# Kernel tuning notes

Measured on AMD Instinct MI355X. Metric: run time of the kernel, lower is better.

Reference implementation:

```python
"""Hybrid bidirectional encoder layer (parallel gated MLA + dilated sliding-window attention, ConvFFN channel mixer,
RMSNorm pre-norm with adaLN conditioning), applied with shared weights to two request groups.

Inputs:  x_prompt (BATCH, SEQ, D_MODEL), x_sample (DEC_BATCH, DEC_SEQ, D_MODEL),
         c_prompt (BATCH, D_MODEL), c_sample (DEC_BATCH, D_MODEL), weights (per-layer ones stacked on a leading DEPTH axis).
Outputs: (y_prompt (BATCH, SEQ, D_MODEL), y_sample (DEC_BATCH, DEC_SEQ, D_MODEL)).
"""
import jax, jax.numpy as jnp
from jax import lax
import numpy as np

D_MODEL = 1024
BATCH = 8
SEQ = 2048
DEPTH = 1
DEC_BATCH = 4
DEC_SEQ = 8192

MLA_HEADS = 16
QK_NOPE = 64
QK_ROPE = 32
V_DIM = 64
Q_LORA = 384
KV_LORA = 256
ROPE_THETA = 10000.0
DIL_CONFIGS = ((128, 1), (512, 4), (2048, 16))
DIL_HEADS_PER_GROUP = 4
DIL_HEADS = DIL_HEADS_PER_GROUP * len(DIL_CONFIGS)
DIL_HEAD_DIM = 64
D_FF = 2816
CONV_WIDTH = 3
Q_BLOCK = 128
EPS = 1e-6
IN_SPLITS = (Q_LORA, KV_LORA, QK_ROPE, 3 * DIL_HEADS * DIL_HEAD_DIM, D_MODEL, D_MODEL)
IN_COLS = Q_LORA + KV_LORA + QK_ROPE + 3 * DIL_HEADS * DIL_HEAD_DIM + 2 * D_MODEL


def rmsnorm(x, g):
    xf = x.astype(jnp.float32)
    y = xf * lax.rsqrt(jnp.mean(xf * xf, axis=-1, keepdims=True) + EPS)
    return (y * g.astype(jnp.float32)).astype(x.dtype)


def rope_cos_sin(seq_len):
    inv = ROPE_THETA ** (-jnp.arange(0, QK_ROPE, 2, dtype=jnp.float32) / QK_ROPE)
    ang = jnp.arange(seq_len, dtype=jnp.float32)[:, None] * inv[None, :]
    return jnp.cos(ang), jnp.sin(ang)


def apply_rope(x, cos, sin):
    cos = cos.astype(x.dtype)
    sin = sin.astype(x.dtype)
    x1, x2 = jnp.split(x, 2, axis=-1)
    return jnp.concatenate([x1 * cos - x2 * sin, x1 * sin + x2 * cos], axis=-1)


def mla_attention(q_nope, q_rope, k_nope, k_rope, v):
    B, S, H, _ = q_nope.shape
    nb = S // Q_BLOCK
    scale = (QK_NOPE + QK_ROPE) ** -0.5
    qn = q_nope.reshape(B, nb, Q_BLOCK, H, QK_NOPE).transpose(1, 0, 2, 3, 4)
    qr = q_rope.reshape(B, nb, Q_BLOCK, H, QK_ROPE).transpose(1, 0, 2, 3, 4)

    def block(args):
        qn_b, qr_b = args
        s = (jnp.einsum('bqhd,bkhd->bhqk', qn_b, k_nope)
             + jnp.einsum('bqhr,bkr->bhqk', qr_b, k_rope)).astype(jnp.float32) * scale
        p = jax.nn.softmax(s, axis=-1)
        return jnp.einsum('bhqk,bkhd->bqhd', p.astype(v.dtype), v)

    o = lax.map(block, (qn, qr))
    return o.transpose(1, 0, 2, 3, 4).reshape(B, S, H * V_DIM)


def dilated_group_attention(q, k, v, slopes, window, dilation):
    B, S, Hg, dh = q.shape
    n_side = (window // 2) // dilation
    pad = n_side * dilation
    offsets = jnp.arange(-n_side, n_side + 1) * dilation
    kp = jnp.pad(k, ((0, 0), (pad, pad), (0, 0), (0, 0)))
    vp = jnp.pad(v, ((0, 0), (pad, pad), (0, 0), (0, 0)))
    alibi = -slopes[:, None] * jnp.abs(offsets).astype(jnp.float32)[None, :]
    scale = dh ** -0.5
    nb = S // Q_BLOCK
    qb = q.reshape(B, nb, Q_BLOCK, Hg, dh).transpose(1, 0, 2, 3, 4)
    starts = jnp.arange(nb) * Q_BLOCK

    def block(args):
        q_b, t0 = args
        pos = t0 + jnp.arange(Q_BLOCK)[:, None] + offsets[None, :]
        valid = (pos >= 0) & (pos < S)
        idx = pos + pad
        k_g = jnp.take(kp, idx, axis=1)
        v_g = jnp.take(vp, idx, axis=1)
        s = jnp.einsum('bqhd,bqjhd->bhqj', q_b, k_g).astype(jnp.float32) * scale + alibi[None, :, None, :]
        s = jnp.where(valid[None, None], s, -jnp.inf)
        lse = jax.nn.logsumexp(s, axis=-1)
        p = jnp.exp(s - lse[..., None])
        o = jnp.einsum('bhqj,bqjhd->bqhd', p.astype(v.dtype), v_g)
        return o, lse.transpose(0, 2, 1)

    o, lse = lax.map(block, (qb, starts))
    o = o.transpose(1, 0, 2, 3, 4).reshape(B, S, Hg, dh)
    lse = lse.transpose(1, 0, 2, 3).reshape(B, S, Hg)
    return o, lse


def dwconv_centered(u, w, b):
    S = u.shape[1]
    half = CONV_WIDTH // 2
    up = jnp.pad(u, ((0, 0), (half, half), (0, 0)))
    out = b
    for j in range(CONV_WIDTH):
        out = out + up[:, j:j + S] * w[j]
    return out


def encoder_layer(x, c, ada_w, ada_b, norm1_g, w_in, q_norm_g, kv_norm_g, w_uq, w_ukv,
                  p_a, p_b, w_out, norm2_g, w_up, conv_w, conv_b, w_down):
    B, S, D = x.shape
    mod = jnp.einsum('bd,de->be', jax.nn.silu(c), ada_w) + ada_b
    sh1, sc1, gt1, sh2, sc2, gt2 = jnp.split(mod, 6, axis=-1)

    h = rmsnorm(x, norm1_g) * (1 + sc1[:, None]) + sh1[:, None]
    z = jnp.einsum('bsd,de->bse', h, w_in)
    cuts = list(np.cumsum(IN_SPLITS)[:-1])
    c_q, c_kv, k_r, qkv_d, gate_a, gate_b = jnp.split(z, cuts, axis=-1)

    q = jnp.einsum('bsr,re->bse', rmsnorm(c_q, q_norm_g), w_uq).reshape(B, S, MLA_HEADS, QK_NOPE + QK_ROPE)
    q_nope, q_rope = q[..., :QK_NOPE], q[..., QK_NOPE:]
    kv = jnp.einsum('bsr,re->bse', rmsnorm(c_kv, kv_norm_g), w_ukv).reshape(B, S, MLA_HEADS, QK_NOPE + V_DIM)
    k_nope, v_a = kv[..., :QK_NOPE], kv[..., QK_NOPE:]
    cos, sin = rope_cos_sin(S)
    q_rope = apply_rope(q_rope, cos[:, None, :], sin[:, None, :])
    k_rope = apply_rope(k_r, cos, sin)
    o_a = mla_attention(q_nope, q_rope, k_nope, k_rope, v_a)

    qkv = qkv_d.reshape(B, S, 3, DIL_HEADS, DIL_HEAD_DIM)
    slopes = 2.0 ** (-8.0 * jnp.arange(1, DIL_HEADS + 1, dtype=jnp.float32) / DIL_HEADS)
    outs, lses = [], []
    for g, (window, dilation) in enumerate(DIL_CONFIGS):
        hs = slice(g * DIL_HEADS_PER_GROUP, (g + 1) * DIL_HEADS_PER_GROUP)
        o_g, lse_g = dilated_group_attention(qkv[:, :, 0, hs], qkv[:, :, 1, hs], qkv[:, :, 2, hs],
                                             slopes[hs], window, dilation)
        outs.append(o_g)
        lses.append(lse_g)
    wts = jax.nn.softmax(jnp.stack(lses, axis=0), axis=0)
    o_b = jnp.sum(wts[..., None].astype(x.dtype) * jnp.stack(outs, axis=0), axis=0)
    o_b = o_b.reshape(B, S, DIL_HEADS_PER_GROUP * DIL_HEAD_DIM)

    g_a = jax.nn.sigmoid(gate_a.astype(jnp.float32)).astype(x.dtype)
    g_b = jax.nn.sigmoid(gate_b.astype(jnp.float32)).astype(x.dtype)
    merged = g_a * jnp.einsum('bse,ed->bsd', o_a, p_a) + g_b * jnp.einsum('bse,ed->bsd', o_b, p_b)
    x = x + gt1[:, None] * jnp.einsum('bsd,de->bse', merged, w_out)

    h2 = rmsnorm(x, norm2_g) * (1 + sc2[:, None]) + sh2[:, None]
    up = jnp.einsum('bsd,df->bsf', h2, w_up)
    u, gv = jnp.split(up, 2, axis=-1)
    u = dwconv_centered(u, conv_w, conv_b)
    ff = jnp.einsum('bsf,fd->bsd', jax.nn.gelu(u) * gv, w_down)
    x = x + gt2[:, None] * ff
    return x


def setup_inputs(seed: int = 0) -> dict:
    key = jax.random.key(seed)
    ks = jax.random.split(key, 24)
    f32 = jnp.float32

    def nrm(k, shape, fan_in):
        return jax.random.normal(k, shape, f32) * (fan_in ** -0.5)

    def gain(k, shape):
        return 1.0 + 0.05 * jax.random.normal(k, shape, f32)

    L = DEPTH
    return {
        'x_prompt': jax.random.normal(ks[0], (BATCH, SEQ, D_MODEL), f32),
        'x_sample': jax.random.normal(ks[1], (DEC_BATCH, DEC_SEQ, D_MODEL), f32),
        'c_prompt': jax.random.normal(ks[2], (BATCH, D_MODEL), f32),
        'c_sample': jax.random.normal(ks[3], (DEC_BATCH, D_MODEL), f32),
        'ada_w': nrm(ks[4], (L, D_MODEL, 6 * D_MODEL), D_MODEL),
        'ada_b': 0.02 * jax.random.normal(ks[5], (L, 6 * D_MODEL), f32),
        'norm1_g': gain(ks[6], (L, D_MODEL)),
        'w_in': nrm(ks[7], (L, D_MODEL, IN_COLS), D_MODEL),
        'q_norm_g': gain(ks[8], (L, Q_LORA)),
        'kv_norm_g': gain(ks[9], (L, KV_LORA)),
        'w_uq': nrm(ks[10], (L, Q_LORA, MLA_HEADS * (QK_NOPE + QK_ROPE)), Q_LORA),
        'w_ukv': nrm(ks[11], (L, KV_LORA, MLA_HEADS * (QK_NOPE + V_DIM)), KV_LORA),
        'p_a': nrm(ks[12], (L, MLA_HEADS * V_DIM, D_MODEL), MLA_HEADS * V_DIM),
        'p_b': nrm(ks[13], (L, DIL_HEADS_PER_GROUP * DIL_HEAD_DIM, D_MODEL), DIL_HEADS_PER_GROUP * DIL_HEAD_DIM),
        'w_out': nrm(ks[14], (L, D_MODEL, D_MODEL), D_MODEL),
        'norm2_g': gain(ks[15], (L, D_MODEL)),
        'w_up': nrm(ks[16], (L, D_MODEL, 2 * D_FF), D_MODEL),
        'conv_w': nrm(ks[17], (L, CONV_WIDTH, D_FF), CONV_WIDTH),
        'conv_b': 0.02 * jax.random.normal(ks[18], (L, D_FF), f32),
        'w_down': nrm(ks[19], (L, D_FF, D_MODEL), D_FF),
        'normf_g': gain(ks[20], (D_MODEL,)),
    }


def reference(x_prompt, x_sample, c_prompt, c_sample, ada_w, ada_b, norm1_g, w_in, q_norm_g, kv_norm_g,
              w_uq, w_ukv, p_a, p_b, w_out, norm2_g, w_up, conv_w, conv_b, w_down, normf_g):
    def trunk(x, c):
        for l in range(DEPTH):
            x = encoder_layer(x, c, ada_w[l], ada_b[l], norm1_g[l], w_in[l], q_norm_g[l], kv_norm_g[l],
                              w_uq[l], w_ukv[l], p_a[l], p_b[l], w_out[l], norm2_g[l], w_up[l],
                              conv_w[l], conv_b[l], w_down[l])
        return rmsnorm(x, normf_g)

    y_prompt = trunk(x_prompt, c_prompt)
    y_sample = trunk(x_sample, c_sample)
    return (y_prompt, y_sample)
```

## Files before the change

kernel.hip:

```cpp
#include <hip/hip_runtime.h>
#include <hip/hip_cooperative_groups.h>
#include <cstdio>
#include <cstdint>
namespace cg = cooperative_groups;

#ifndef MEGA
#define MEGA 1
#endif

#define LAS __attribute__((address_space(3)))
typedef unsigned short bf16_t;
typedef short bf16x8 __attribute__((ext_vector_type(8)));
typedef short s16x4 __attribute__((ext_vector_type(4)));
typedef float f32x2 __attribute__((ext_vector_type(2)));
typedef float f32x4 __attribute__((ext_vector_type(4)));
typedef float f32x16 __attribute__((ext_vector_type(16)));
typedef unsigned u32x2 __attribute__((ext_vector_type(2)));
typedef unsigned u32x4 __attribute__((ext_vector_type(4)));

constexpr int D = 1024, CH = 16384, NCHUNK = 3, ZLD = 5120, NUP = 5632, DFF = 2816;

constexpr float EPS = 1e-6f, LOG2E = 1.4426950408889634f, LN2 = 0.6931471805599453f;
constexpr float QSCALE = 0.10206207261596577f * LOG2E;
constexpr float DSCALE = 0.125f * LOG2E;

constexpr size_t MiB = 1u << 20;
constexpr size_t WS_WIN = 2 * MiB, WS_WUQ = 12 * MiB, WS_WUKV = 14 * MiB, WS_PA = 15 * MiB, WS_PB = 17 * MiB, WS_WOUT = 18 * MiB,
                 WS_WUP = 20 * MiB, WS_WDOWN = 31 * MiB;
constexpr size_t WS_MOD = 37 * MiB, WS_ROPE = 38 * MiB  , WS_RSTD = 39 * MiB + 512 * 1024;
constexpr size_t WS_H = 40 * MiB, WS_Z = 72 * MiB, WS_Q = 232 * MiB, WS_KF = 280 * MiB, WS_V = 328 * MiB, WS_OA = 360 * MiB, WS_OB = 392 * MiB,
                 WS_OG = 400 * MiB, WS_LSE = 448 * MiB, WS_T = 232 * MiB, WS_MERGED = 296 * MiB, WS_UP = 72 * MiB, WS_ACT = 248 * MiB, WS_END = 449 * MiB;

constexpr int LDS_BYTES = 147456;

__device__ __forceinline__ unsigned cvt_pk_bf16(float lo, float hi) { unsigned r; asm volatile("v_cvt_pk_bf16_f32 %0, %1, %2" : "=v"(r) : "v"(lo), "v"(hi)); return r; }
__device__ __forceinline__ float bf2f(unsigned short b) { return __uint_as_float((unsigned)b << 16); }
__device__ __forceinline__ float bflo(unsigned w) { return __uint_as_float(w << 16); }
__device__ __forceinline__ float bfhi(unsigned w) { return __uint_as_float(w & 0xffff0000u); }
__device__ __forceinline__ float wave_sum(float v) {
#pragma unroll
    for (int o = 1; o < 64; o <<= 1) v += __shfl_xor(v, o);
    return v;
}
__device__ __forceinline__ float swap_max(float m) { auto rr = __builtin_amdgcn_permlane32_swap(__float_as_uint(m), __float_as_uint(m), false, false); return fmaxf(__uint_as_float(rr[0]), __uint_as_float(rr[1])); }
__device__ __forceinline__ float swap_add(float m) { auto rr = __builtin_amdgcn_permlane32_swap(__float_as_uint(m), __float_as_uint(m), false, false); return __uint_as_float(rr[0]) + __uint_as_float(rr[1]); }
__device__ __forceinline__ s16x4 vtr(LAS const unsigned char* p) { return __builtin_bit_cast(s16x4, __builtin_amdgcn_ds_read_tr16_b64_v4i16((LAS s16x4*)p)); }
__device__ __forceinline__ float sigmoidf_(float x) { return __builtin_amdgcn_rcpf(1.0f + __builtin_amdgcn_exp2f(-x * LOG2E)); }

struct ChunkP { const float* x; float* out; int S, Sshift, nseq, seqbase; };

namespace pg8 {
constexpr int BM = 256, BK = 64, HALF = 128, HTB = HALF * BK * 2, STAGE_BYTES = 8 * HTB, NXCD = 8, WGM = 8;
__host__ __device__ __forceinline__ int lds_byte(int r, int c) { const int st = (r >> 4) * 2 + (c >> 5), rr = r & 15, cc = c & 31, ob = rr * 64 + cc * 2; return st * 1024 + (ob ^ (((ob >> 9) & 1) << 5)); }
__host__ __device__ __forceinline__ void stage_rc(int b, int& R, int& C) { const int st = b / 1024, sb = b % 1024, swz = sb ^ (((sb >> 9) & 1) << 5); R = (st >> 1) * 16 + swz / 64; C = (st & 1) * 32 + (swz % 64) / 2; }
__host__ __device__ __forceinline__ int perm32(int rho) { const int n = rho >> 4, i = rho & 15; return 8 * (i >> 2) + 4 * n + (i & 3); }
struct Unit { int pm, pn; };
struct Gemm { const bf16_t* A; const bf16_t* Bt; int M, N, K, lda; };
struct StaticOrder {
    int nM, nN, nwg, G, c;
    __device__ void init(int M, int N, int G_, int c_) { nM = M / BM; nN = N / BM; nwg = nM * nN; G = G_; c = c_; }
    __device__ bool next(int i, Unit& u) const {
        const long L = (long)i * G + c; if (L >= nwg) return false;
        int wgid = (int)L; { const int q = nwg / NXCD, r = nwg % NXCD, xcd = wgid % NXCD, off = wgid / NXCD; wgid = (xcd < r ? xcd * (q + 1) : r * (q + 1) + (xcd - r) * q) + off; }
        const int nig = WGM * nN, gid = wgid / nig, fm = gid * WGM, gsz = (nM - fm) < WGM ? (nM - fm) : WGM;
// ... 175 lines not shown
            for (int m = 0; m < 4; ++m) { const int row = row0 + ai * HALF + m * 16;
#pragma unroll
                for (int bj = 0; bj < 2; ++bj) { const int col = col0 + bj * HALF; const u32x4 gw = *(const u32x4*)(Z + (size_t)row * ZLD + 4096 + col);
                    const u32x4 tw = *(const u32x4*)(T + (size_t)row * D + col); f32x4 v0 = {bflo(tw.x), bfhi(tw.x), bflo(tw.y), bfhi(tw.y)}, v1 = {bflo(tw.z), bfhi(tw.z), bflo(tw.w), bfhi(tw.w)};
                    const f32x4 a0 = acc[ai][bj][m][0], a1 = acc[ai][bj][m][1];
                    v0[0] += a0[0] * bflo(gw.x); v0[1] += a0[1] * bfhi(gw.x); v0[2] += a0[2] * bflo(gw.y); v0[3] += a0[3] * bfhi(gw.y);
                    v1[0] += a1[0] * bflo(gw.z); v1[1] += a1[1] * bfhi(gw.z); v1[2] += a1[2] * bflo(gw.w); v1[3] += a1[3] * bfhi(gw.w);
                    *(u32x4*)(O + (size_t)row * D + col) = pack8(v0, v1); }
                asm volatile("" ::: "memory"); }
    }
};
struct EpiResid {
    const float* base; float* out; const float* mod; int goff, Sshift, seqbase; int mode; bf16_t* x1;
    __device__ __forceinline__ void operator()(EPI_ARGS) const {
        const int row0 = u.pm * BM + wr * 64 + fr, col0 = u.pn * BM + wc * 32 + 8 * fq;
        const float* gt = mod + (size_t)(seqbase + ((u.pm * BM) >> Sshift)) * 6144 + goff + col0;
        f32x4 g[2][2];
#pragma unroll
        for (int bj = 0; bj < 2; ++bj) { g[bj][0] = *(const f32x4*)(gt + bj * HALF); g[bj][1] = *(const f32x4*)(gt + bj * HALF + 4); }
#pragma unroll
        for (int ai = 0; ai < 2; ++ai)
#pragma unroll
            for (int m = 0; m < 4; ++m) { const size_t off = (size_t)(row0 + ai * HALF + m * 16) * D + col0;
#pragma unroll
                for (int bj = 0; bj < 2; ++bj) {
                    if (mode == 0) { const f32x4 b0 = *(const f32x4*)(base + off + bj * HALF), b1 = *(const f32x4*)(base + off + bj * HALF + 4);
                        *(u32x4*)(x1 + off + bj * HALF) = pack8(b0 + g[bj][0] * acc[ai][bj][m][0], b1 + g[bj][1] * acc[ai][bj][m][1]); }
                    else { const u32x4 w = *(const u32x4*)(x1 + off + bj * HALF); const f32x4 b0 = {bflo(w.x), bfhi(w.x), bflo(w.y), bfhi(w.y)}, b1 = {bflo(w.z), bfhi(w.z), bflo(w.w), bfhi(w.w)};
                        *(u32x4*)(x1 + off + bj * HALF) = pack8(b0 + g[bj][0] * acc[ai][bj][m][0], b1 + g[bj][1] * acc[ai][bj][m][1]); } }
                if (m & 1) asm volatile("" ::: "memory"); }
    }
};

struct EpiAny {
    int kind;
    bf16_t* O; int ldc; int sig_pn;
    bf16_t* Q; bf16_t* KF; bf16_t* V; const float* rstd; const float* rope; int S, Sshift;
    bf16_t* T; const bf16_t* Z;
    const float* base; float* out; const float* mod; int goff, seqbase; int rmode; bf16_t* x1;
    __device__ __forceinline__ void operator()(EPI_ARGS) const {
        if (kind == 0) { EpiStore e{O, ldc, sig_pn}; e(acc, u, wr, wc, fr, fq); }
        else if (kind == 1) { EpiQ e{Q, rstd, rope, S, Sshift}; e(acc, u, wr, wc, fr, fq); }
        else if (kind == 2) { EpiKV e{KF, V, rstd, S, Sshift}; e(acc, u, wr, wc, fr, fq); }
        else if (kind == 3) { EpiGateA e{T, Z}; e(acc, u, wr, wc, fr, fq); }
        else if (kind == 4) { EpiGateB e{T, Z, O}; e(acc, u, wr, wc, fr, fq); }
        else { EpiResid e{base, out, mod, goff, Sshift, seqbase, rmode, x1}; e(acc, u, wr, wc, fr, fq); }
    }
};
}

__device__ const float ROPE_INV[16] = {1.000000000e+00f, 5.623413324e-01f, 3.162277639e-01f, 1.778279394e-01f, 1.000000015e-01f, 5.623413250e-02f, 3.162277490e-02f, 1.778279431e-02f,
                                       9.999999776e-03f, 5.623413250e-03f, 3.162277630e-03f, 1.778279431e-03f, 1.000000047e-03f, 5.623413017e-04f, 3.162277571e-04f, 1.778279402e-04f};
__device__ __forceinline__ int perm_rope(int i) { return i < 16 ? 2 * i : 2 * (i - 16) + 1; }
__device__ __forceinline__ int rowmap(int kind, int n) {
    if (kind == 1) return n < 640 ? n : (n < 672 ? 640 + perm_rope(n - 640) : n + 96);
    if (kind == 2) { const int h = n / 96, c = n - h * 96; return c < 64 ? n : h * 96 + 64 + perm_rope(c - 64); }
    if (kind == 3) { const int h = n >> 7, c = n & 127; return c < 64 ? h * 64 + c : 1024 + h * 64 + (c - 64); }
    return n;
}
__device__ __forceinline__ void transpose_item(const float* W, int K, int N, bf16_t* WT, int kind, const float* ks, LAS float* scr, int item, int lane) {
    const int nblk = N / 32, kb = item / nblk, nb = item - kb * nblk, k0 = 64 * kb, n0 = 32 * nb;
#pragma unroll 8
    for (int i = 0; i < 32; ++i) { const int kk = 2 * i + (lane >> 5); float w = W[(size_t)(k0 + kk) * N + n0 + (lane & 31)]; if (ks) w *= ks[k0 + kk]; scr[kk * 33 + (lane & 31)] = w; }
    asm volatile("s_waitcnt lgkmcnt(0)" ::: "memory");
    const int c = lane & 7;
#pragma unroll
    for (int j = 0; j < 4; ++j) { const int n = (lane >> 3) + 8 * j; const LAS float* s = scr + (8 * c) * 33 + n;
        u32x4 o; o.x = cvt_pk_bf16(s[0 * 33], s[1 * 33]); o.y = cvt_pk_bf16(s[2 * 33], s[3 * 33]); o.z = cvt_pk_bf16(s[4 * 33], s[5 * 33]); o.w = cvt_pk_bf16(s[6 * 33], s[7 * 33]);
        *(u32x4*)(WT + (size_t)rowmap(kind, n0 + n) * K + k0 + 8 * c) = o; }
    asm volatile("s_waitcnt lgkmcnt(0)" ::: "memory");
}

__device__ __forceinline__ void norm_mod_row(const float* xrow, bf16_t* orow, const float* g, const float* sc, const float* sh, int lane) {
    const f32x4* xr = (const f32x4*)xrow + lane; f32x4 v[4]; float s = 0.f;
#pragma unroll
    for (int j = 0; j < 4; ++j) { v[j] = xr[64 * j]; s += (v[j].x * v[j].x + v[j].y * v[j].y) + (v[j].z * v[j].z + v[j].w * v[j].w); }
    const float rstd = 1.0f / sqrtf(wave_sum(s) * (1.f / D) + EPS);
    u32x2* o8 = (u32x2*)orow + lane;
#pragma unroll
    for (int j = 0; j < 4; ++j) { const f32x4 gg = ((const f32x4*)g)[lane + 64 * j], ss = ((const f32x4*)sc)[lane + 64 * j], hh = ((const f32x4*)sh)[lane + 64 * j];
        const f32x4 o = v[j] * rstd * gg * (ss + 1.0f) + hh; u32x2 w; w.x = cvt_pk_bf16(o.x, o.y); w.y = cvt_pk_bf16(o.z, o.w); o8[64 * j] = w; }
}
__device__ __forceinline__ void norm_mod_row16(const bf16_t* xrow, bf16_t* orow, const float* g, const float* sc, const float* sh, int lane) {
    const u32x2* xr = (const u32x2*)xrow + lane; f32x4 v[4]; float s = 0.f;
#pragma unroll
    for (int j = 0; j < 4; ++j) { const u32x2 w = xr[64 * j]; v[j] = (f32x4){bflo(w.x), bfhi(w.x), bflo(w.y), bfhi(w.y)}; s += (v[j].x * v[j].x + v[j].y * v[j].y) + (v[j].z * v[j].z + v[j].w * v[j].w); }
    const float rstd = 1.0f / sqrtf(wave_sum(s) * (1.f / D) + EPS);
    u32x2* o8 = (u32x2*)orow + lane;
#pragma unroll
    for (int j = 0; j < 4; ++j) { const f32x4 gg = ((const f32x4*)g)[lane + 64 * j], ss = ((const f32x4*)sc)[lane + 64 * j], hh = ((const f32x4*)sh)[lane + 64 * j];
// ... 226 lines not shown
        if (old + 1u == (gen + 1u) * nloc) {
            __builtin_amdgcn_fence(__ATOMIC_RELEASE, "agent");
            asm volatile("s_waitcnt vmcnt(0)" ::: "memory");
            const unsigned og = xb_add(&bar[XB_TOP], 1u);
            const unsigned tg = og / nx;
            if (og + 1u == (tg + 1u) * nx) xb_add(&bar[XB_TOPGEN], 1u);
            else XB_SPIN(xb_ld(&bar[XB_TOPGEN]) == tg, bar);
            __builtin_amdgcn_fence(__ATOMIC_ACQUIRE, "agent");
            xb_add(&bar[XB_XGEN(b.x)], 1u);
            asm volatile("s_waitcnt vmcnt(0)" ::: "memory");
        } else {
            XB_SPIN(xb_ld(&bar[XB_XGEN(b.x)]) == gen, bar);
            __builtin_amdgcn_fence(__ATOMIC_ACQUIRE, "agent");
            asm volatile("s_waitcnt vmcnt(0)" ::: "memory");
        }
    }
    __syncthreads();
}

constexpr int SPC = 13, NSTEP = 1 + SPC * NCHUNK + 1;
struct Args { const float* in[21]; float* out; unsigned char* ws; int ph_lo, ph_hi; };

__global__ void __launch_bounds__(512, 2) fwd_kernel(Args args) {
    extern __shared__ __attribute__((aligned(16))) unsigned char lds_raw[];
    LAS unsigned char* lds = (LAS unsigned char*)lds_raw;
    const int wave0 = __builtin_amdgcn_readfirstlane(threadIdx.x >> 6);
#if MEGA
    volatile LAS unsigned* bst = (volatile LAS unsigned*)(lds + LDS_BYTES - 16);
    if (threadIdx.x < 2) bst[threadIdx.x] = 0u;
    __syncthreads();
    XcdBarrier xbar = xcd_barrier_post((unsigned*)args.ws + 4096, bst, (int)threadIdx.x);
#endif
    for (int ph = args.ph_lo; ph < args.ph_hi; ++ph) {
    int tid_l = wave0 * 64 + (int)__builtin_amdgcn_mbcnt_hi(~0u, __builtin_amdgcn_mbcnt_lo(~0u, 0u)); asm volatile("" : "+v"(tid_l));
    unsigned char* ws = args.ws; asm volatile("" : "+s"(ws));
    const int tid = tid_l, lane = tid & 63; const int wave = wave0;
    const int G = gridDim.x, bx = blockIdx.x; const int vcu = (G % 8 == 0) ? (bx % 8) * (G / 8) + bx / 8 : bx;
    const int gw = vcu * 8 + wave, NGW = G * 8;
    bf16_t* Win_t = (bf16_t*)(ws + WS_WIN); bf16_t* Wuq_t = (bf16_t*)(ws + WS_WUQ); bf16_t* Wukv_t = (bf16_t*)(ws + WS_WUKV); bf16_t* Pa_t = (bf16_t*)(ws + WS_PA);
    bf16_t* Pb_t = (bf16_t*)(ws + WS_PB); bf16_t* Wout_t = (bf16_t*)(ws + WS_WOUT); bf16_t* Wup_t = (bf16_t*)(ws + WS_WUP); bf16_t* Wdown_t = (bf16_t*)(ws + WS_WDOWN);
    float* MOD = (float*)(ws + WS_MOD); float* ROPE = (float*)(ws + WS_ROPE); float* RSTD = (float*)(ws + WS_RSTD);
    bf16_t* Hb = (bf16_t*)(ws + WS_H); bf16_t* Zb = (bf16_t*)(ws + WS_Z); bf16_t* Qb = (bf16_t*)(ws + WS_Q); bf16_t* KFb = (bf16_t*)(ws + WS_KF); bf16_t* Vb = (bf16_t*)(ws + WS_V);
    bf16_t* OAb = (bf16_t*)(ws + WS_OA); bf16_t* OBb = (bf16_t*)(ws + WS_OB); float* OGb = (float*)(ws + WS_OG); float* LSEb = (float*)(ws + WS_LSE);
    bf16_t* Tb = (bf16_t*)(ws + WS_T); bf16_t* MGb = (bf16_t*)(ws + WS_MERGED); bf16_t* X1b = (bf16_t*)(ws + WS_OA); bf16_t* UPb = (bf16_t*)(ws + WS_UP); bf16_t* ACTb = (bf16_t*)(ws + WS_ACT);
    bool sync_after = true;
        if (ph == 0) {
            if (bx < 96) {
                LAS float* sl = (LAS float*)lds;
                LAS float* part = (LAS float*)(lds + 49152);
                for (int idx = tid; idx < 12 * 1024; idx += 512) { const int b = idx >> 10, d = idx & 1023; const float c = b < 8 ? args.in[2][b * 1024 + d] : args.in[3][(b - 8) * 1024 + d];
                    sl[d * 12 + b] = c / (1.0f + __expf(-c)); }
                __syncthreads();
                const int e = bx * 64 + lane; float acc[12];
#pragma unroll
                for (int b = 0; b < 12; ++b) acc[b] = 0.f;
                const float* wp = args.in[4] + (size_t)(wave * 128) * 6144 + e;
#pragma unroll 8
                for (int d = 0; d < 128; ++d) { const float w = wp[(size_t)d * 6144]; const LAS f32x4* s4 = (const LAS f32x4*)(sl + (wave * 128 + d) * 12);
                    const f32x4 a = s4[0], b4 = s4[1], c4 = s4[2];
                    acc[0] += a.x * w; acc[1] += a.y * w; acc[2] += a.z * w; acc[3] += a.w * w; acc[4] += b4.x * w; acc[5] += b4.y * w; acc[6] += b4.z * w; acc[7] += b4.w * w;
                    acc[8] += c4.x * w; acc[9] += c4.y * w; acc[10] += c4.z * w; acc[11] += c4.w * w; }
#pragma unroll
                for (int b = 0; b < 12; ++b) part[(wave * 12 + b) * 64 + lane] = acc[b];
                __syncthreads();
                if (wave == 0) {
#pragma unroll
                    for (int b = 0; b < 12; ++b) { float s = args.in[5][e];
#pragma unroll
                        for (int w = 0; w < 8; ++w) s += part[(w * 12 + b) * 64 + lane];
                        MOD[b * 6144 + e] = s; } }
                __syncthreads();
            }
            for (int idx = bx * 512 + tid; idx < 8192 * 16; idx += G * 512) { const int pos = idx >> 4, i = idx & 15; const float ang = (float)pos * ROPE_INV[i];
                const double tt = (double)ang * 0.15915494309189535; const float fr_ = (float)(tt - floor(tt));
                ROPE[idx] = __builtin_amdgcn_cosf(fr_); ROPE[131072 + idx] = __builtin_amdgcn_sinf(fr_); }
            {
                LAS float* scr = (LAS float*)(lds + wave * 16384);
                constexpr int I_IN = 16 * 157, I_UQ = 6 * 48, I_UKV = 4 * 64, I_PA = 16 * 32, I_PB = 4 * 32, I_OUT = 16 * 32, I_UP = 16 * 176, I_DOWN = 44 * 32;
                constexpr int NITEMS = I_IN + I_UQ + I_UKV + I_PA + I_PB + I_OUT + I_UP + I_DOWN;
                for (int it = gw; it < NITEMS; it += NGW) {
                    int r = it; const float* W; int K, N, kind = 0; bf16_t* WT; const float* ks = nullptr;
                    if (r < I_IN) { W = args.in[7]; K = 1024; N = 5024; WT = Win_t; kind = 1; }
                    else if ((r -= I_IN) < I_UQ) { W = args.in[10]; K = 384; N = 1536; WT = Wuq_t; kind = 2; ks = args.in[8]; }
                    else if ((r -= I_UQ) < I_UKV) { W = args.in[11]; K = 256; N = 2048; WT = Wukv_t; kind = 3; ks = args.in[9]; }
                    else if ((r -= I_UKV) < I_PA) { W = args.in[12]; K = 1024; N = 1024; WT = Pa_t; }
                    else if ((r -= I_PA) < I_PB) { W = args.in[13]; K = 256; N = 1024; WT = Pb_t; }
                    else if ((r -= I_PB) < I_OUT) { W = args.in[14]; K = 1024; N = 1024; WT = Wout_t; }
                    else if ((r -= I_OUT) < I_UP) { W = args.in[16]; K = 1024; N = 5632; WT = Wup_t; }
                    else { r -= I_UP; W = args.in[19]; K = 2816; N = 1024; WT = Wdown_t; }
                    transpose_item(W, K, N, WT, kind, ks, scr, r, lane);
                }
                for (int idx = bx * 512 + tid; idx < 96 * 128; idx += G * 512) *(u32x4*)(Win_t + (size_t)672 * 1024 + (size_t)idx * 8) = (u32x4){0u, 0u, 0u, 0u};
            }
            __syncthreads();
        } else if (ph == NSTEP - 1) {
            float* o = args.out + (size_t)(NCHUNK - 1) * CH * D;
            for (int m = gw; m < CH; m += NGW) final_norm_row(X1b + (size_t)m * D, o + (size_t)m * D, args.in[20], lane);
        } else {
            const int c = (ph - 1) / SPC, k = (ph - 1) - SPC * c;
            ChunkP P;
            if (c == 0) { P.x = args.in[0]; P.S = 2048; P.Sshift = 11; P.nseq = 8; P.seqbase = 0; }
            else { P.x = args.in[1] + (size_t)(c - 1) * CH * D; P.S = 8192; P.Sshift = 13; P.nseq = 2; P.seqbase = 8 + 2 * (c - 1); }
            P.out = args.out + (size_t)c * CH * D;
            sync_after = !(k == 3 || k == 6);
            pg8::Gemm g{}; pg8::EpiAny E{}; bool is_gemm = true;
            E.S = P.S; E.Sshift = P.Sshift; E.seqbase = P.seqbase; E.rstd = RSTD; E.rope = ROPE; E.Z = Zb; E.T = Tb; E.mod = MOD;
            if (k == 1) { g = pg8::Gemm{Hb, Win_t, CH, ZLD, 1024, 1024}; E.kind = 0; E.O = Zb; E.ldc = ZLD; E.sig_pn = 12; }
            else if (k == 3) { g = pg8::Gemm{Zb, Wuq_t, CH, 1536, 384, ZLD}; E.kind = 1; E.Q = Qb; }
            else if (k == 4) { g = pg8::Gemm{Zb + 384, Wukv_t, CH, 2048, 256, ZLD}; E.kind = 2; E.KF = KFb; E.V = Vb; }
            else if (k == 6) { g = pg8::Gemm{OAb, Pa_t, CH, 1024, 1024, 1024}; E.kind = 3; }
            else if (k == 7) { g = pg8::Gemm{OBb, Pb_t, CH, 1024, 256, 256}; E.kind = 4; E.O = MGb; }
            else if (k == 8) { g = pg8::Gemm{MGb, Wout_t, CH, 1024, 1024, 1024}; E.kind = 5; E.base = P.x; E.out = P.out; E.goff = 2048; E.rmode = 0; E.x1 = X1b; }
            else if (k == 10) { g = pg8::Gemm{Hb, Wup_t, CH, NUP, 1024, 1024}; E.kind = 0; E.O = UPb; E.ldc = NUP; E.sig_pn = 1 << 30; }
            else if (k == 12) { g = pg8::Gemm{ACTb, Wdown_t, CH, 1024, DFF, DFF}; E.kind = 5; E.base = P.out; E.out = P.out; E.goff = 5120; E.rmode = 1; E.x1 = X1b; }
            else is_gemm = false;
            if (is_gemm) { pg8::StaticOrder S; S.init(g.M, g.N, G, bx); pg8::gemm_phase(lds, g, S, E, tid); }
            else if (k == 0) {
                if (c > 0) { float* o = args.out + (size_t)(c - 1) * CH * D; for (int m = gw; m < CH; m += NGW) final_norm_row(X1b + (size_t)m * D, o + (size_t)m * D, args.in[20], lane); }
                for (int m = gw; m < CH; m += NGW) { const float* md = MOD + (size_t)(P.seqbase + (m >> P.Sshift)) * 6144;
                    norm_mod_row(P.x + (size_t)m * D, Hb + (size_t)m * D, args.in[6], md + 1024, md, lane); }
            } else if (k == 2) {
                for (int m = gw; m < CH; m += NGW) {
                    const unsigned* zr = (const unsigned*)(Zb + (size_t)m * ZLD);
                    float sq = 0.f, skv = 0.f;
#pragma unroll
                    for (int j = 0; j < 3; ++j) { const unsigned w = zr[lane + 64 * j]; const float a = bflo(w), b = bfhi(w); sq += a * a + b * b; }
#pragma unroll
                    for (int j = 0; j < 2; ++j) { const unsigned w = zr[192 + lane + 64 * j]; const float a = bflo(w), b = bfhi(w); skv += a * a + b * b; }
                    sq = wave_sum(sq); skv = wave_sum(skv);
                    if (lane == 0) { RSTD[2 * m] = 1.0f / sqrtf(sq * (1.f / 384.f) + EPS); RSTD[2 * m + 1] = 1.0f / sqrtf(skv * (1.f / 256.f) + EPS); }
                    const int seq = m >> P.Sshift, pos = m & (P.S - 1);
                    unsigned pr = 0u;
                    { const int i = lane & 15; const unsigned w = zr[320 + i]; const float a = bflo(w), b = bfhi(w); const float cs = ROPE[pos * 16 + i], sn = ROPE[131072 + pos * 16 + i];
                      pr = cvt_pk_bf16(a * cs - b * sn, a * sn + b * cs); }
                    u32x4 o; const int b4 = 4 * (lane & 3);
                    o.x = __shfl(pr, b4); o.y = __shfl(pr, b4 + 1); o.z = __shfl(pr, b4 + 2); o.w = __shfl(pr, b4 + 3);
                    const int head = lane >> 2;
                    *(u32x4*)(KFb + ((size_t)((seq * 16 + head) << P.Sshift) + pos) * 96 + 64 + 8 * (lane & 3)) = o;
                }
                LAS unsigned char* wl = lds + wave * 4096;
                for (int task = gw; task < CH * 12 / 32; task += NGW) dil_task(Zb, OGb, LSEb, P.S, task, wl, lane);
            } else if (k == 5) {
                for (int it = bx * 512 + tid; it < CH * 32; it += G * 512) { const int row = it >> 5, j = (it >> 3) & 3, d8 = (it & 7) * 8;
                    const float l0 = LSEb[row * 12 + j], l1 = LSEb[row * 12 + 4 + j], l2 = LSEb[row * 12 + 8 + j]; const float mx = fmaxf(l0, fmaxf(l1, l2));
                    float w0 = __expf(l0 - mx), w1 = __expf(l1 - mx), w2 = __expf(l2 - mx); const float inv = 1.0f / (w0 + w1 + w2); w0 *= inv; w1 *= inv; w2 *= inv;
                    const float* p0 = OGb + ((size_t)row * 12 + j) * 64 + d8; const float* p1 = p0 + 4 * 64; const float* p2 = p0 + 8 * 64;
                    const f32x4 a0 = *(const f32x4*)p0 * w0 + *(const f32x4*)p1 * w1 + *(const f32x4*)p2 * w2;
                    const f32x4 a1 = *(const f32x4*)(p0 + 4) * w0 + *(const f32x4*)(p1 + 4) * w1 + *(const f32x4*)(p2 + 4) * w2;
                    *(u32x4*)(OBb + (size_t)row * 256 + j * 64 + d8) = pg8::pack8(a0, a1); }
                const int nqb = P.S >> 9, nunits = P.nseq * 16 * nqb;
                for (int uidx = vcu; uidx < nunits; uidx += G) { const int pair = uidx / nqb, qb = uidx - pair * nqb; const int seq = pair >> 4, head = pair & 15;
                    const size_t hb = (size_t)pair << P.Sshift;
                    mla::attn_unit(Qb + hb * 96, KFb + hb * 96, Vb + hb * 64, OAb + ((size_t)seq << P.Sshift) * D + head * 64, P.S, qb, lds, tid); }
            } else if (k == 9) {
                for (int m = gw; m < CH; m += NGW) { const float* md = MOD + (size_t)(P.seqbase + (m >> P.Sshift)) * 6144;
                    norm_mod_row16(X1b + (size_t)m * D, Hb + (size_t)m * D, args.in[15], md + 4096, md + 3072, lane); }
            } else if (k == 11) {
                for (int it = bx * 512 + tid; it < (CH / 16) * 352; it += G * 512) {
                    const int rb = it / 352, f0 = (it - rb * 352) * 8; const int r0 = rb * 16, pos0 = r0 & (P.S - 1);
                    float w0[8], w1[8], w2[8], cb[8];
                    { const f32x4* wp = (const f32x4*)(args.in[17] + f0); const f32x4 a0 = wp[0], a1 = wp[1], b0 = wp[DFF / 4], b1 = wp[DFF / 4 + 1], c0 = wp[2 * DFF / 4], c1 = wp[2 * DFF / 4 + 1];
                      const f32x4* bp = (const f32x4*)(args.in[18] + f0); const f32x4 d0 = bp[0], d1 = bp[1];
#pragma unroll
                      for (int e = 0; e < 4; ++e) { w0[e] = a0[e]; w0[4 + e] = a1[e]; w1[e] = b0[e]; w1[4 + e] = b1[e]; w2[e] = c0[e]; w2[4 + e] = c1[e]; cb[e] = d0[e]; cb[4 + e] = d1[e]; } }
                    const bf16_t* up = UPb + (size_t)r0 * NUP + f0;
                    u32x4 uu[18], gg[16];
                    uu[0] = (u32x4){0u, 0u, 0u, 0u}; if (pos0 > 0) uu[0] = *(const u32x4*)(up - NUP);
#pragma unroll
                    for (int i = 0; i < 16; ++i) { uu[i + 1] = *(const u32x4*)(up + (size_t)i * NUP); gg[i] = *(const u32x4*)(up + (size_t)i * NUP + DFF); }
                    uu[17] = (u32x4){0u, 0u, 0u, 0u}; if (pos0 + 16 < P.S) uu[17] = *(const u32x4*)(up + (size_t)16 * NUP);
#pragma unroll
                    for (int i = 0; i < 16; ++i) {
                        float r[8];
#pragma unroll
                        for (int q = 0; q < 4; ++q) {
                            const float pl = bflo(uu[i][q]), ph_ = bfhi(uu[i][q]), cl = bflo(uu[i + 1][q]), chh = bfhi(uu[i + 1][q]), nl = bflo(uu[i + 2][q]), nh = bfhi(uu[i + 2][q]);
                            const float xl = cb[2 * q] + w0[2 * q] * pl + w1[2 * q] * cl + w2[2 * q] * nl, xh = cb[2 * q + 1] + w0[2 * q + 1] * ph_ + w1[2 * q + 1] * chh + w2[2 * q + 1] * nh;
                            const float yl = 0.7978845608028654f * (xl + 0.044715f * xl * xl * xl), yh = 0.7978845608028654f * (xh + 0.044715f * xh * xh * xh);
                            r[2 * q] = xl * sigmoidf_(2.0f * yl) * bflo(gg[i][q]); r[2 * q + 1] = xh * sigmoidf_(2.0f * yh) * bfhi(gg[i][q]);
                        }
                        u32x4 o; o.x = cvt_pk_bf16(r[0], r[1]); o.y = cvt_pk_bf16(r[2], r[3]); o.z = cvt_pk_bf16(r[4], r[5]); o.w = cvt_pk_bf16(r[6], r[7]);
                        *(u32x4*)(ACTb + (size_t)(r0 + i) * DFF + f0) = o;
                    }
                }
            }
        }
#if MEGA
        if (sync_after && ph + 1 < args.ph_hi) { if (ph == 0) cg::this_grid().sync(); else xcd_barrier(xbar, wave0 * 64 + (int)__builtin_amdgcn_mbcnt_hi(~0u, __builtin_amdgcn_mbcnt_lo(~0u, 0u))); }
#else
        (void)sync_after;
#endif
    }
}

extern "C" void kernel_launch(void* const* d_in, const int* in_sizes, int n_in, void* d_out, int out_size, void* d_ws, size_t ws_size, hipStream_t stream) {
    static int grid = 0;
    if (grid == 0) {
        if (n_in != 21 || ws_size < WS_END) { fprintf(stderr, "kernel_launch: unexpected n_in %d / ws_size %zu\n", n_in, ws_size); grid = -1; return; }
        int dev = 0, cus = 0, per_cu = 0;
        (void)hipGetDevice(&dev); (void)hipDeviceGetAttribute(&cus, hipDeviceAttributeMultiprocessorCount, dev);
        (void)hipFuncSetAttribute((const void*)fwd_kernel, hipFuncAttributeMaxDynamicSharedMemorySize, LDS_BYTES);
        (void)hipOccupancyMaxActiveBlocksPerMultiprocessor(&per_cu, (const void*)fwd_kernel, 512, LDS_BYTES);
        (void)hipGetLastError();
        if (per_cu < 1) fprintf(stderr, "kernel_launch: occupancy query says %d blocks/CU\n", per_cu);
        grid = cus;
    }
    if (grid < 0) return;
    Args a{};
    for (int i = 0; i < 21; ++i) a.in[i] = (const float*)d_in[i];
    a.out = (float*)d_out; a.ws = (unsigned char*)d_ws;
#if MEGA
    (void)hipMemsetAsync(d_ws, 0, 65536, stream);
    a.ph_lo = 0; a.ph_hi = NSTEP;
    void* kargs[] = {&a};
    hipError_t e = hipLaunchCooperativeKernel((const void*)fwd_kernel, dim3(grid), dim3(512), kargs, LDS_BYTES, stream);
    if (e != hipSuccess) fprintf(stderr, "cooperative launch failed: %s (grid %d)\n", hipGetErrorString(e), grid);
#else
    for (int ph = 0; ph < NSTEP; ++ph) { a.ph_lo = ph; a.ph_hi = ph + 1; hipLaunchKernelGGL(fwd_kernel, dim3(grid), dim3(512), LDS_BYTES, stream, a);
#ifdef PROBE_DUP
        if (ph > 0 && ph < NSTEP - 1 && ((PROBE_DUP >> ((ph - 1) % SPC)) & 1)) hipLaunchKernelGGL(fwd_kernel, dim3(grid), dim3(512), LDS_BYTES, stream, a);
#endif
// ... 4 lines not shown
```

Measured before the change: 4.645 ms.

## Fuse depthwise conv and GELU gating into up-projection GEMM epilogue

The up-projection weight columns are permuted so that each 128-column tile holds matching up and gate channels. The GEMM epilogue then applies the width-3 depthwise conv, GELU and gate directly from accumulators, exchanging neighbour rows through DPP lane shifts and LDS. Tile-boundary rows are written as fp32 partials to a new edge buffer, and a small fixup phase finishes them. This removes the round trip of the large bf16 UP tensor through memory in the separate conv phase, at the cost of a more complex epilogue, more register pressure and an extra edge workspace.

New measurement: 4.531 ms. 2.4% less time.

```diff
diff --git a/kernel.hip b/kernel.hip
--- a/kernel.hip
+++ b/kernel.hip
@@ -29,7 +29,7 @@
                  WS_WUP = 20 * MiB, WS_WDOWN = 31 * MiB;
 constexpr size_t WS_MOD = 37 * MiB, WS_ROPE = 38 * MiB  , WS_RSTD = 39 * MiB + 512 * 1024;
 constexpr size_t WS_H = 40 * MiB, WS_Z = 72 * MiB, WS_Q = 232 * MiB, WS_KF = 280 * MiB, WS_V = 328 * MiB, WS_OA = 360 * MiB, WS_OB = 392 * MiB,
-                 WS_OG = 400 * MiB, WS_LSE = 448 * MiB, WS_T = 232 * MiB, WS_MERGED = 296 * MiB, WS_UP = 72 * MiB, WS_ACT = 248 * MiB, WS_END = 449 * MiB;
+                 WS_OG = 400 * MiB, WS_LSE = 448 * MiB, WS_T = 232 * MiB, WS_MERGED = 296 * MiB, WS_UP = 72 * MiB, WS_ACT = 248 * MiB, WS_EDGE = 449 * MiB  , WS_END = 454 * MiB;
 
 constexpr int LDS_BYTES = 147456;
 
@@ -271,19 +271,78 @@
     }
 };
 
+__device__ __forceinline__ float dpp_prev(float oldv, float v) { return __int_as_float(__builtin_amdgcn_update_dpp(__float_as_int(oldv), __float_as_int(v), 0x111, 0xf, 0xf, false)); }
+__device__ __forceinline__ float dpp_next(float oldv, float v) { return __int_as_float(__builtin_amdgcn_update_dpp(__float_as_int(oldv), __float_as_int(v), 0x101, 0xf, 0xf, false)); }
+__device__ __forceinline__ float dpp_ror1(float v)  { return __int_as_float(__builtin_amdgcn_update_dpp(0, __float_as_int(v), 0x121, 0xf, 0xf, false)); }
+__device__ __forceinline__ float dpp_ror15(float v) { return __int_as_float(__builtin_amdgcn_update_dpp(0, __float_as_int(v), 0x12F, 0xf, 0xf, false)); }
+__device__ __forceinline__ float gelu_tanh_(float x) { const float y = 0.7978845608028654f * (x + 0.044715f * x * x * x); return x * sigmoidf_(2.0f * y); }
+struct EpiConv {
+    bf16_t* ACT; const float* cw; const float* cbias; float* EDGEU; float* PARTP; float* PARTG; LAS unsigned char* xl;
+    __device__ __forceinline__ void operator()(EPI_ARGS) const {
+#define UU(ai, m, e) acc[ai][0][m][(e) >> 2][(e) & 3]
+#define GG(ai, m, e) acc[ai][1][m][(e) >> 2][(e) & 3]
+        const int c0 = u.pn * 128 + wc * 32 + 8 * fq;
+        float w0[8], w1[8], w2[8], cb[8];
+        { const f32x4* wp = (const f32x4*)(cw + c0); const f32x4 a0 = wp[0], a1 = wp[1], b0 = wp[DFF / 4], b1 = wp[DFF / 4 + 1], d0 = wp[2 * DFF / 4], d1 = wp[2 * DFF / 4 + 1];
+          const f32x4* bp = (const f32x4*)(cbias + c0); const f32x4 e0 = bp[0], e1 = bp[1];
+#pragma unroll
+          for (int e = 0; e < 4; ++e) { w0[e] = a0[e]; w0[4 + e] = a1[e]; w1[e] = b0[e]; w1[4 + e] = b1[e]; w2[e] = d0[e]; w2[4 + e] = d1[e]; cb[e] = e0[e]; cb[4 + e] = e1[e]; } }
+        LAS float* XE = (LAS float*)xl;
+#pragma unroll
+        for (int ai = 0; ai < 2; ++ai) { const int blk = 2 * ai + wr;
+            if (fr == 0) {
+#pragma unroll
+                for (int e = 0; e < 8; ++e) XE[((blk * 2 + 0) * 4 + wc) * 32 + fq * 8 + e] = UU(ai, 0, e); }
+            if (fr == 15) {
+#pragma unroll
+                for (int e = 0; e < 8; ++e) XE[((blk * 2 + 1) * 4 + wc) * 32 + fq * 8 + e] = UU(ai, 3, e); } }
+        if (wr == 0 && fr == 0) { float* ep = EDGEU + (size_t)(u.pm * 2 + 0) * DFF + c0; *(f32x4*)ep = acc[0][0][0][0]; *(f32x4*)(ep + 4) = acc[0][0][0][1]; }
+        if (wr == 1 && fr == 15) { float* ep = EDGEU + (size_t)(u.pm * 2 + 1) * DFF + c0; *(f32x4*)ep = acc[1][0][3][0]; *(f32x4*)(ep + 4) = acc[1][0][3][1]; }
+        asm volatile("s_waitcnt lgkmcnt(0)" ::: "memory"); __builtin_amdgcn_s_barrier(); asm volatile("" ::: "memory");
+#pragma unroll
+        for (int ai = 0; ai < 2; ++ai) { const int blk = 2 * ai + wr;
+#pragma unroll
+            for (int m = 0; m < 4; ++m) { const int row = u.pm * BM + ai * HALF + wr * 64 + m * 16 + fr;
+                float pre[8], r[8], ex[8];
+#pragma unroll
+                for (int e = 0; e < 8; ++e) ex[e] = 0.f;
+                if (m == 0 && blk > 0 && fr == 0) {
+#pragma unroll
+                    for (int e = 0; e < 8; ++e) ex[e] = XE[(((blk - 1) * 2 + 1) * 4 + wc) * 32 + fq * 8 + e]; }
+                if (m == 3 && blk < 3 && fr == 15) {
+#pragma unroll
+                    for (int e = 0; e < 8; ++e) ex[e] = XE[(((blk + 1) * 2 + 0) * 4 + wc) * 32 + fq * 8 + e]; }
+#pragma unroll
+                for (int e = 0; e < 8; ++e) { const float uc = UU(ai, m, e);
+                    const float oldp = (m == 0) ? ex[e] : dpp_ror1(UU(ai, m == 0 ? 0 : m - 1, e));
+                    const float oldn = (m == 3) ? ex[e] : dpp_ror15(UU(ai, m == 3 ? 3 : m + 1, e));
+                    const float up_ = dpp_prev(oldp, uc), un_ = dpp_next(oldn, uc);
+                    pre[e] = cb[e] + w0[e] * up_ + w1[e] * uc + w2[e] * un_; r[e] = gelu_tanh_(pre[e]) * GG(ai, m, e); }
+                const bool edge0 = (blk == 0 && m == 0 && fr == 0), edge1 = (blk == 3 && m == 3 && fr == 15);
+                if (edge0 || edge1) { const size_t o = (size_t)(u.pm * 2 + (edge1 ? 1 : 0)) * DFF + c0;
+                    *(f32x4*)(PARTP + o) = (f32x4){pre[0], pre[1], pre[2], pre[3]}; *(f32x4*)(PARTP + o + 4) = (f32x4){pre[4], pre[5], pre[6], pre[7]};
+                    *(f32x4*)(PARTG + o) = acc[ai][1][m][0]; *(f32x4*)(PARTG + o + 4) = acc[ai][1][m][1]; }
+                else { u32x4 w; w.x = cvt_pk_bf16(r[0], r[1]); w.y = cvt_pk_bf16(r[2], r[3]); w.z = cvt_pk_bf16(r[4], r[5]); w.w = cvt_pk_bf16(r[6], r[7]);
+                    *(u32x4*)(ACT + (size_t)row * DFF + c0) = w; }
+                asm volatile("" ::: "memory"); }
+        }
+#undef UU
+#undef GG
+    }
+};
+
 struct EpiAny {
     int kind;
-    bf16_t* O; int ldc; int sig_pn;
-    bf16_t* Q; bf16_t* KF; bf16_t* V; const float* rstd; const float* rope; int S, Sshift;
-    bf16_t* T; const bf16_t* Z;
-    const float* base; float* out; const float* mod; int goff, seqbase; int rmode; bf16_t* x1;
+    unsigned char* ws;
+    int S, Sshift, seqbase, goff, rmode; const float* base; const float* cw; const float* cbias; LAS unsigned char* xl;
     __device__ __forceinline__ void operator()(EPI_ARGS) const {
-        if (kind == 0) { EpiStore e{O, ldc, sig_pn}; e(acc, u, wr, wc, fr, fq); }
-        else if (kind == 1) { EpiQ e{Q, rstd, rope, S, Sshift}; e(acc, u, wr, wc, fr, fq); }
-        else if (kind == 2) { EpiKV e{KF, V, rstd, S, Sshift}; e(acc, u, wr, wc, fr, fq); }
-        else if (kind == 3) { EpiGateA e{T, Z}; e(acc, u, wr, wc, fr, fq); }
-        else if (kind == 4) { EpiGateB e{T, Z, O}; e(acc, u, wr, wc, fr, fq); }
-        else { EpiResid e{base, out, mod, goff, Sshift, seqbase, rmode, x1}; e(acc, u, wr, wc, fr, fq); }
+        if (kind == 0) { EpiStore e{(bf16_t*)(ws + WS_Z), ZLD, 12}; e(acc, u, wr, wc, fr, fq); }
+        else if (kind == 1) { EpiQ e{(bf16_t*)(ws + WS_Q), (const float*)(ws + WS_RSTD), (const float*)(ws + WS_ROPE), S, Sshift}; e(acc, u, wr, wc, fr, fq); }
+        else if (kind == 2) { EpiKV e{(bf16_t*)(ws + WS_KF), (bf16_t*)(ws + WS_V), (const float*)(ws + WS_RSTD), S, Sshift}; e(acc, u, wr, wc, fr, fq); }
+        else if (kind == 3) { EpiGateA e{(bf16_t*)(ws + WS_T), (const bf16_t*)(ws + WS_Z)}; e(acc, u, wr, wc, fr, fq); }
+        else if (kind == 4) { EpiGateB e{(const bf16_t*)(ws + WS_T), (const bf16_t*)(ws + WS_Z), (bf16_t*)(ws + WS_MERGED)}; e(acc, u, wr, wc, fr, fq); }
+        else if (kind == 5) { EpiResid e{base, nullptr, (const float*)(ws + WS_MOD), goff, Sshift, seqbase, rmode, (bf16_t*)(ws + WS_OA)}; e(acc, u, wr, wc, fr, fq); }
+        else { float* ed = (float*)(ws + WS_EDGE); EpiConv e{(bf16_t*)(ws + WS_ACT), cw, cbias, ed, ed + 128 * DFF, ed + 256 * DFF, xl}; e(acc, u, wr, wc, fr, fq); }
     }
 };
 }
@@ -295,6 +354,7 @@
     if (kind == 1) return n < 640 ? n : (n < 672 ? 640 + perm_rope(n - 640) : n + 96);
     if (kind == 2) { const int h = n / 96, c = n - h * 96; return c < 64 ? n : h * 96 + 64 + perm_rope(c - 64); }
     if (kind == 3) { const int h = n >> 7, c = n & 127; return c < 64 ? h * 64 + c : 1024 + h * 64 + (c - 64); }
+    if (kind == 4) { const int f = n < DFF ? n : n - DFF; return (f >> 7) * 256 + (n < DFF ? 0 : 128) + (f & 127); }
     return n;
 }
 __device__ __forceinline__ void transpose_item(const float* W, int K, int N, bf16_t* WT, int kind, const float* ks, LAS float* scr, int item, int lane) {
@@ -587,9 +647,10 @@
     XcdBarrier xbar = xcd_barrier_post((unsigned*)args.ws + 4096, bst, (int)threadIdx.x);
 #endif
     for (int ph = args.ph_lo; ph < args.ph_hi; ++ph) {
-    int tid_l = wave0 * 64 + (int)__builtin_amdgcn_mbcnt_hi(~0u, __builtin_amdgcn_mbcnt_lo(~0u, 0u)); asm volatile("" : "+v"(tid_l));
+    unsigned zl = 0u; asm volatile("" : "+s"(zl)); int wave_l = wave0; asm volatile("" : "+s"(wave_l));
+    int tid_l = wave_l * 64 + (int)__builtin_amdgcn_mbcnt_hi(~0u, __builtin_amdgcn_mbcnt_lo(~0u, zl)); asm volatile("" : "+v"(tid_l));
     unsigned char* ws = args.ws; asm volatile("" : "+s"(ws));
-    const int tid = tid_l, lane = tid & 63; const int wave = wave0;
+    const int tid = tid_l, lane = tid & 63; const int wave = wave_l;
     const int G = gridDim.x, bx = blockIdx.x; const int vcu = (G % 8 == 0) ? (bx % 8) * (G / 8) + bx / 8 : bx;
     const int gw = vcu * 8 + wave, NGW = G * 8;
     bf16_t* Win_t = (bf16_t*)(ws + WS_WIN); bf16_t* Wuq_t = (bf16_t*)(ws + WS_WUQ); bf16_t* Wukv_t = (bf16_t*)(ws + WS_WUKV); bf16_t* Pa_t = (bf16_t*)(ws + WS_PA);
@@ -597,7 +658,7 @@
     float* MOD = (float*)(ws + WS_MOD); float* ROPE = (float*)(ws + WS_ROPE); float* RSTD = (float*)(ws + WS_RSTD);
     bf16_t* Hb = (bf16_t*)(ws + WS_H); bf16_t* Zb = (bf16_t*)(ws + WS_Z); bf16_t* Qb = (bf16_t*)(ws + WS_Q); bf16_t* KFb = (bf16_t*)(ws + WS_KF); bf16_t* Vb = (bf16_t*)(ws + WS_V);
     bf16_t* OAb = (bf16_t*)(ws + WS_OA); bf16_t* OBb = (bf16_t*)(ws + WS_OB); float* OGb = (float*)(ws + WS_OG); float* LSEb = (float*)(ws + WS_LSE);
-    bf16_t* Tb = (bf16_t*)(ws + WS_T); bf16_t* MGb = (bf16_t*)(ws + WS_MERGED); bf16_t* X1b = (bf16_t*)(ws + WS_OA); bf16_t* UPb = (bf16_t*)(ws + WS_UP); bf16_t* ACTb = (bf16_t*)(ws + WS_ACT);
+    bf16_t* Tb = (bf16_t*)(ws + WS_T); bf16_t* MGb = (bf16_t*)(ws + WS_MERGED); float* EDGEb = (float*)(ws + WS_EDGE); bf16_t* X1b = (bf16_t*)(ws + WS_OA); bf16_t* UPb = (bf16_t*)(ws + WS_UP); bf16_t* ACTb = (bf16_t*)(ws + WS_ACT);
     bool sync_after = true;
         if (ph == 0) {
             if (bx < 96) {
@@ -641,7 +702,7 @@
                     else if ((r -= I_UKV) < I_PA) { W = args.in[12]; K = 1024; N = 1024; WT = Pa_t; }
                     else if ((r -= I_PA) < I_PB) { W = args.in[13]; K = 256; N = 1024; WT = Pb_t; }
                     else if ((r -= I_PB) < I_OUT) { W = args.in[14]; K = 1024; N = 1024; WT = Wout_t; }
-                    else if ((r -= I_OUT) < I_UP) { W = args.in[16]; K = 1024; N = 5632; WT = Wup_t; }
+                    else if ((r -= I_OUT) < I_UP) { W = args.in[16]; K = 1024; N = 5632; WT = Wup_t; kind = 4; }
                     else { r -= I_UP; W = args.in[19]; K = 2816; N = 1024; WT = Wdown_t; }
                     transpose_item(W, K, N, WT, kind, ks, scr, r, lane);
                 }
@@ -659,15 +720,15 @@
             P.out = args.out + (size_t)c * CH * D;
             sync_after = !(k == 3 || k == 6);
             pg8::Gemm g{}; pg8::EpiAny E{}; bool is_gemm = true;
-            E.S = P.S; E.Sshift = P.Sshift; E.seqbase = P.seqbase; E.rstd = RSTD; E.rope = ROPE; E.Z = Zb; E.T = Tb; E.mod = MOD;
-            if (k == 1) { g = pg8::Gemm{Hb, Win_t, CH, ZLD, 1024, 1024}; E.kind = 0; E.O = Zb; E.ldc = ZLD; E.sig_pn = 12; }
-            else if (k == 3) { g = pg8::Gemm{Zb, Wuq_t, CH, 1536, 384, ZLD}; E.kind = 1; E.Q = Qb; }
-            else if (k == 4) { g = pg8::Gemm{Zb + 384, Wukv_t, CH, 2048, 256, ZLD}; E.kind = 2; E.KF = KFb; E.V = Vb; }
+            E.ws = ws; E.S = P.S; E.Sshift = P.Sshift; E.seqbase = P.seqbase;
+            if (k == 1) { g = pg8::Gemm{Hb, Win_t, CH, ZLD, 1024, 1024}; E.kind = 0; }
+            else if (k == 3) { g = pg8::Gemm{Zb, Wuq_t, CH, 1536, 384, ZLD}; E.kind = 1; }
+            else if (k == 4) { g = pg8::Gemm{Zb + 384, Wukv_t, CH, 2048, 256, ZLD}; E.kind = 2; }
             else if (k == 6) { g = pg8::Gemm{OAb, Pa_t, CH, 1024, 1024, 1024}; E.kind = 3; }
-            else if (k == 7) { g = pg8::Gemm{OBb, Pb_t, CH, 1024, 256, 256}; E.kind = 4; E.O = MGb; }
-            else if (k == 8) { g = pg8::Gemm{MGb, Wout_t, CH, 1024, 1024, 1024}; E.kind = 5; E.base = P.x; E.out = P.out; E.goff = 2048; E.rmode = 0; E.x1 = X1b; }
-            else if (k == 10) { g = pg8::Gemm{Hb, Wup_t, CH, NUP, 1024, 1024}; E.kind = 0; E.O = UPb; E.ldc = NUP; E.sig_pn = 1 << 30; }
-            else if (k == 12) { g = pg8::Gemm{ACTb, Wdown_t, CH, 1024, DFF, DFF}; E.kind = 5; E.base = P.out; E.out = P.out; E.goff = 5120; E.rmode = 1; E.x1 = X1b; }
+            else if (k == 7) { g = pg8::Gemm{OBb, Pb_t, CH, 1024, 256, 256}; E.kind = 4; }
+            else if (k == 8) { g = pg8::Gemm{MGb, Wout_t, CH, 1024, 1024, 1024}; E.kind = 5; E.base = P.x; E.goff = 2048; E.rmode = 0; }
+            else if (k == 10) { g = pg8::Gemm{Hb, Wup_t, CH, NUP, 1024, 1024}; E.kind = 6; E.cw = args.in[17]; E.cbias = args.in[18]; E.xl = lds + 131072; }
+            else if (k == 12) { g = pg8::Gemm{ACTb, Wdown_t, CH, 1024, DFF, DFF}; E.kind = 5; E.base = nullptr; E.goff = 5120; E.rmode = 1; }
             else is_gemm = false;
             if (is_gemm) { pg8::StaticOrder S; S.init(g.M, g.N, G, bx); pg8::gemm_phase(lds, g, S, E, tid); }
             else if (k == 0) {
@@ -711,37 +772,25 @@
                 for (int m = gw; m < CH; m += NGW) { const float* md = MOD + (size_t)(P.seqbase + (m >> P.Sshift)) * 6144;
                     norm_mod_row16(X1b + (size_t)m * D, Hb + (size_t)m * D, args.in[15], md + 4096, md + 3072, lane); }
             } else if (k == 11) {
-                for (int it = bx * 512 + tid; it < (CH / 16) * 352; it += G * 512) {
-                    const int rb = it / 352, f0 = (it - rb * 352) * 8; const int r0 = rb * 16, pos0 = r0 & (P.S - 1);
-                    float w0[8], w1[8], w2[8], cb[8];
-                    { const f32x4* wp = (const f32x4*)(args.in[17] + f0); const f32x4 a0 = wp[0], a1 = wp[1], b0 = wp[DFF / 4], b1 = wp[DFF / 4 + 1], c0 = wp[2 * DFF / 4], c1 = wp[2 * DFF / 4 + 1];
-                      const f32x4* bp = (const f32x4*)(args.in[18] + f0); const f32x4 d0 = bp[0], d1 = bp[1];
-#pragma unroll
-                      for (int e = 0; e < 4; ++e) { w0[e] = a0[e]; w0[4 + e] = a1[e]; w1[e] = b0[e]; w1[4 + e] = b1[e]; w2[e] = c0[e]; w2[4 + e] = c1[e]; cb[e] = d0[e]; cb[4 + e] = d1[e]; } }
-                    const bf16_t* up = UPb + (size_t)r0 * NUP + f0;
-                    u32x4 uu[18], gg[16];
-                    uu[0] = (u32x4){0u, 0u, 0u, 0u}; if (pos0 > 0) uu[0] = *(const u32x4*)(up - NUP);
-#pragma unroll
-                    for (int i = 0; i < 16; ++i) { uu[i + 1] = *(const u32x4*)(up + (size_t)i * NUP); gg[i] = *(const u32x4*)(up + (size_t)i * NUP + DFF); }
-                    uu[17] = (u32x4){0u, 0u, 0u, 0u}; if (pos0 + 16 < P.S) uu[17] = *(const u32x4*)(up + (size_t)16 * NUP);
-#pragma unroll
-                    for (int i = 0; i < 16; ++i) {
-                        float r[8];
-#pragma unroll
-                        for (int q = 0; q < 4; ++q) {
-                            const float pl = bflo(uu[i][q]), ph_ = bfhi(uu[i][q]), cl = bflo(uu[i + 1][q]), chh = bfhi(uu[i + 1][q]), nl = bflo(uu[i + 2][q]), nh = bfhi(uu[i + 2][q]);
-                            const float xl = cb[2 * q] + w0[2 * q] * pl + w1[2 * q] * cl + w2[2 * q] * nl, xh = cb[2 * q + 1] + w0[2 * q + 1] * ph_ + w1[2 * q + 1] * chh + w2[2 * q + 1] * nh;
-                            const float yl = 0.7978845608028654f * (xl + 0.044715f * xl * xl * xl), yh = 0.7978845608028654f * (xh + 0.044715f * xh * xh * xh);
-                            r[2 * q] = xl * sigmoidf_(2.0f * yl) * bflo(gg[i][q]); r[2 * q + 1] = xh * sigmoidf_(2.0f * yh) * bfhi(gg[i][q]);
-                        }
-                        u32x4 o; o.x = cvt_pk_bf16(r[0], r[1]); o.y = cvt_pk_bf16(r[2], r[3]); o.z = cvt_pk_bf16(r[4], r[5]); o.w = cvt_pk_bf16(r[6], r[7]);
-                        *(u32x4*)(ACTb + (size_t)(r0 + i) * DFF + f0) = o;
-                    }
+                for (int it = bx * 512 + tid; it < 128 * 352; it += G * 512) {
+                    const int r = it / 352, f0 = (it - r * 352) * 8; const int which = r & 1, pm = r >> 1; const int pos0 = (pm * 256) & (P.S - 1);
+                    const bool has_nb = which == 0 ? (pos0 > 0) : (pos0 + 256 < P.S);
+                    const float* nb = EDGEb + (size_t)(which == 0 ? (pm - 1) * 2 + 1 : (pm + 1) * 2) * DFF + f0;
+                    const float* wv = args.in[17] + (which == 0 ? 0 : 2 * DFF) + f0;
+                    const float* pp = EDGEb + (size_t)128 * DFF + (size_t)r * DFF + f0; const float* pg = EDGEb + (size_t)256 * DFF + (size_t)r * DFF + f0;
+                    float o[8];
+#pragma unroll
+                    for (int h = 0; h < 2; ++h) { const f32x4 p4 = *(const f32x4*)(pp + 4 * h), g4 = *(const f32x4*)(pg + 4 * h), w4 = *(const f32x4*)(wv + 4 * h);
+                        f32x4 n4 = (f32x4){0.f, 0.f, 0.f, 0.f}; if (has_nb) n4 = *(const f32x4*)(nb + 4 * h);
+#pragma unroll
+                        for (int e = 0; e < 4; ++e) o[4 * h + e] = pg8::gelu_tanh_(p4[e] + w4[e] * n4[e]) * g4[e]; }
+                    u32x4 w; w.x = cvt_pk_bf16(o[0], o[1]); w.y = cvt_pk_bf16(o[2], o[3]); w.z = cvt_pk_bf16(o[4], o[5]); w.w = cvt_pk_bf16(o[6], o[7]);
+                    *(u32x4*)(ACTb + (size_t)(pm * 256 + (which ? 255 : 0)) * DFF + f0) = w;
                 }
             }
         }
 #if MEGA
-        if (sync_after && ph + 1 < args.ph_hi) { if (ph == 0) cg::this_grid().sync(); else xcd_barrier(xbar, wave0 * 64 + (int)__builtin_amdgcn_mbcnt_hi(~0u, __builtin_amdgcn_mbcnt_lo(~0u, 0u))); }
+        if (sync_after && ph + 1 < args.ph_hi) { if (ph == 0) cg::this_grid().sync(); else { int tb = tid; asm volatile("" : "+v"(tb)); xcd_barrier(xbar, tb); } }
 #else
         (void)sync_after;
 #endif
```
